# Optimization experiments

Hardware: AMD Instinct MI355X
Metric: run time of the kernel (lower is better)

## Reference

```python
import jax, jax.numpy as jnp
from jax import lax

D_MODEL = 4096
BATCH = 4
SEQ = 2048
DEPTH = 2

PLE_DIM = 256
N_BRANCHES = 3
BRANCH_WIDTH = D_MODEL // 2
GMLP_CHUNK = 128
GMLP_GROUPS = 8
SWA_HEAD_DIM = 64
SWA_Q_HEADS = BRANCH_WIDTH // SWA_HEAD_DIM
SWA_KV_HEADS = 4
SWA_WINDOW = 128
SWA_BLOCK = 128
ROT_DIM = SWA_HEAD_DIM // 4
ROPE_THETA = 500000.0
MLSTM_HEADS = 4
MLSTM_V_DIM = BRANCH_WIDTH // MLSTM_HEADS
MLSTM_QK_DIM = MLSTM_V_DIM // 2
MLSTM_CHUNK = 64
GATE_SOFTCAP = 15.0
NORM_EPS = 1e-6
NEG_INF = -1e30

SPLIT_SIZES = (
    BRANCH_WIDTH, BRANCH_WIDTH, BRANCH_WIDTH,
    SWA_Q_HEADS * SWA_HEAD_DIM, SWA_KV_HEADS * SWA_HEAD_DIM,
    SWA_KV_HEADS * SWA_HEAD_DIM, BRANCH_WIDTH,
    MLSTM_HEADS * MLSTM_QK_DIM, MLSTM_HEADS * MLSTM_QK_DIM,
    MLSTM_HEADS * MLSTM_V_DIM, MLSTM_HEADS, MLSTM_HEADS,
    BRANCH_WIDTH, BRANCH_WIDTH,
    N_BRANCHES * D_MODEL,
)
N_IN = sum(SPLIT_SIZES)


def rms_norm(x, g):
    xf = x.astype(jnp.float32)
    y = xf * lax.rsqrt(jnp.mean(xf * xf, axis=-1, keepdims=True) + NORM_EPS)
    return (y * g.astype(jnp.float32)).astype(x.dtype)


def layer_norm(x, g, b):
    xf = x.astype(jnp.float32)
    mu = jnp.mean(xf, axis=-1, keepdims=True)
    var = jnp.mean(jnp.square(xf - mu), axis=-1, keepdims=True)
    y = (xf - mu) * lax.rsqrt(var + NORM_EPS)
    return (y * g.astype(jnp.float32) + b.astype(jnp.float32)).astype(x.dtype)


def softcap(z):
    return GATE_SOFTCAP * jnp.tanh(z / GATE_SOFTCAP)


def apply_partial_rope(t, cos, sin):
    half = ROT_DIM // 2
    t1 = t[..., :half].astype(jnp.float32)
    t2 = t[..., half:ROT_DIM].astype(jnp.float32)
    rot = jnp.concatenate([t1 * cos - t2 * sin, t2 * cos + t1 * sin], axis=-1).astype(t.dtype)
    return jnp.concatenate([rot, t[..., ROT_DIM:]], axis=-1)


def gmlp_branch(u, v, ln_g, ln_b, ws, bs):
    B, S, W = v.shape
    nc = S // GMLP_CHUNK
    u = jax.nn.gelu(u, approximate=False)
    v = layer_norm(jax.nn.gelu(v, approximate=False), ln_g, ln_b)
    vg = v.reshape(B, nc, GMLP_CHUNK, GMLP_GROUPS, W // GMLP_GROUPS)
    w_causal = jnp.tril(ws)
    mixed = jnp.einsum('gts,bnsgc->bntgc', w_causal, vg) + bs.T[None, None, :, :, None]
    return u * mixed.reshape(B, S, W)


def swa_branch(q, k, v, sinks, cos, sin):
    B, S, _ = q.shape
    G = SWA_Q_HEADS // SWA_KV_HEADS
    nb = S // SWA_BLOCK
    q = apply_partial_rope(q.reshape(B, S, SWA_Q_HEADS, SWA_HEAD_DIM), cos, sin)
    k = apply_partial_rope(k.reshape(B, S, SWA_KV_HEADS, SWA_HEAD_DIM), cos, sin)
    v = v.reshape(B, S, SWA_KV_HEADS, SWA_HEAD_DIM)
    qb = q.reshape(B, nb, SWA_BLOCK, SWA_KV_HEADS, G, SWA_HEAD_DIM)

    def band(t):
        tp = jnp.pad(t, ((0, 0), (SWA_BLOCK, 0), (0, 0), (0, 0)))
        tp = tp.reshape(B, nb + 1, SWA_BLOCK, SWA_KV_HEADS, SWA_HEAD_DIM)
        return jnp.concatenate([tp[:, :-1], tp[:, 1:]], axis=2)

    kb, vb = band(k), band(v)
    s = jnp.einsum('bnqhgd,bnkhd->bnhgqk', qb, kb).astype(jnp.float32) * (SWA_HEAD_DIM ** -0.5)
    qi = jnp.arange(SWA_BLOCK)[:, None]
    kj = jnp.arange(2 * SWA_BLOCK)[None, :]
    diff = qi + SWA_BLOCK - kj
    local = (diff >= 0) & (diff < SWA_WINDOW)
    not_pad = (jnp.arange(nb)[:, None, None] > 0) | (kj >= SWA_BLOCK)[None]
    mask = local[None] & not_pad
    s = jnp.where(mask[None, :, None, None], s, NEG_INF)
    sink = sinks.astype(jnp.float32).reshape(SWA_KV_HEADS, G)[None, None, :, :, None, None]
    sink = jnp.broadcast_to(sink, s.shape[:-1] + (1,))
    probs = jax.nn.softmax(jnp.concatenate([s, sink], axis=-1), axis=-1)[..., :-1]
    o = jnp.einsum('bnhgqk,bnkhd->bnqhgd', probs.astype(v.dtype), vb)
    return o.reshape(B, S, SWA_Q_HEADS * SWA_HEAD_DIM)


def mlstm_chunkwise(q, k, v, ig, lf):
    B, S, H, dk = q.shape
    dv = v.shape[-1]
    L = MLSTM_CHUNK
    nc = S // L

    def to_chunks(t):
        if t.ndim == 4:
            return t.reshape(B, nc, L, H, t.shape[-1]).transpose(1, 0, 3, 2, 4)
        return t.reshape(B, nc, L, H).transpose(1, 0, 3, 2)

    causal = jnp.tril(jnp.ones((L, L), dtype=bool))

    def step(carry, xs):
        C, n, m = carry
        qc, kc, vc, ic, fc = xs
        b = jnp.cumsum(fc, axis=-1)
        log_d = b[..., :, None] - b[..., None, :] + ic[..., None, :]
        log_d = jnp.where(causal, log_d, NEG_INF)
        m_inter = b + m[..., None]
        m_t = jnp.maximum(m_inter, jnp.max(log_d, axis=-1))
        s = jnp.einsum('bhqd,bhkd->bhqk', qc, kc) * jnp.exp(log_d - m_t[..., None])
        a = jnp.exp(m_inter - m_t)
        num = jnp.einsum('bhqk,bhkv->bhqv', s, vc) + a[..., None] * jnp.einsum('bhqd,bhdv->bhqv', qc, C)
        den = jnp.sum(s, axis=-1) + a * jnp.einsum('bhqd,bhd->bhq', qc, n)
        h = num / jnp.maximum(jnp.abs(den), jnp.exp(-m_t))[..., None]
        g = b[..., -1]
        w_log = g[..., None] - b + ic
        m_new = jnp.maximum(g + m, jnp.max(w_log, axis=-1))
        w = jnp.exp(w_log - m_new[..., None])
        decay = jnp.exp(g + m - m_new)
        C = decay[..., None, None] * C + jnp.einsum('bhl,bhld,bhlv->bhdv', w, kc, vc)
        n = decay[..., None] * n + jnp.einsum('bhl,bhld->bhd', w, kc)
        return (C, n, m_new), h

    init = (jnp.zeros((B, H, dk, dv), jnp.float32), jnp.zeros((B, H, dk), jnp.float32),
            jnp.zeros((B, H), jnp.float32))
    _, hs = lax.scan(step, init, (to_chunks(q), to_chunks(k), to_chunks(v), to_chunks(ig), to_chunks(lf)))
    return hs.transpose(1, 0, 3, 2, 4).reshape(B, S, H, dv)


def mlstm_branch(q, k, v, i_pre, f_pre, o_pre, ib, fb, norm_g):
    B, S, _ = q.shape
    qf = q.reshape(B, S, MLSTM_HEADS, MLSTM_QK_DIM).astype(jnp.float32) * (MLSTM_QK_DIM ** -0.5)
    kf = k.reshape(B, S, MLSTM_HEADS, MLSTM_QK_DIM).astype(jnp.float32)
    vf = v.reshape(B, S, MLSTM_HEADS, MLSTM_V_DIM).astype(jnp.float32)
    ig = softcap(i_pre.astype(jnp.float32) + ib.astype(jnp.float32))
    lf = jax.nn.log_sigmoid(softcap(f_pre.astype(jnp.float32) + fb.astype(jnp.float32)))
    h = mlstm_chunkwise(qf, kf, vf, ig, lf)
    h = h * lax.rsqrt(jnp.mean(h * h, axis=-1, keepdims=True) + NORM_EPS)
    h = h.reshape(B, S, MLSTM_HEADS * MLSTM_V_DIM) * norm_g.astype(jnp.float32)
    return h.astype(o_pre.dtype) * jax.nn.sigmoid(o_pre)


def split_columns(proj):
    idx, acc = [], 0
    for sz in SPLIT_SIZES[:-1]:
        acc += sz
        idx.append(acc)
    return jnp.split(proj, idx, axis=-1)


def hybrid_layer(x, p_l, cos, sin, norm_pre, w_in, gmlp_ln_g, gmlp_ln_b, gmlp_ws, gmlp_bs,
                 attn_sinks, mlstm_ib, mlstm_fb, mlstm_norm_g, w_branch, w_out, norm_post,
                 ple_proj, ple_norm, ple_gate):
    B, S, D = x.shape
    h = rms_norm(x, norm_pre)
    proj = jnp.einsum('bsd,dn->bsn', h, w_in)
    (a_u, a_v, a_z, b_q, b_k, b_v, b_z,
     c_q, c_k, c_v, c_i, c_f, c_o, c_z, gates) = split_columns(proj)
    y_a = gmlp_branch(a_u, a_v, gmlp_ln_g, gmlp_ln_b, gmlp_ws, gmlp_bs) * jax.nn.silu(a_z)
    y_b = swa_branch(b_q, b_k, b_v, attn_sinks, cos, sin) * jax.nn.silu(b_z)
    y_c = mlstm_branch(c_q, c_k, c_v, c_i, c_f, c_o, mlstm_ib, mlstm_fb, mlstm_norm_g) * jax.nn.silu(c_z)
    ys = jnp.stack([y_a, y_b, y_c], axis=2)
    br = jnp.einsum('bsjc,jcd->bsjd', ys, w_branch)
    g = jax.nn.sigmoid(gates.reshape(B, S, N_BRANCHES, D))
    mixed = jnp.sum(g * br, axis=2)
    x = x + rms_norm(jnp.einsum('bsd,de->bse', mixed, w_out), norm_post)
    e = rms_norm(jnp.einsum('bsp,pd->bsd', p_l, ple_proj), ple_norm)
    x = x + jax.nn.sigmoid(jnp.einsum('bsd,de->bse', x, ple_gate)) * e
    return x


def setup_inputs(seed: int = 0) -> dict:
    key = jax.random.key(seed)
    ks = jax.random.split(key, 20)

    def nrm(k, shape, scale):
        return jax.random.normal(k, shape, jnp.float32) * scale

    x = nrm(ks[0], (BATCH, SEQ, D_MODEL), 1.0)
    p = nrm(ks[1], (DEPTH, BATCH, SEQ, PLE_DIM), 1.0)
    start = jax.random.randint(ks[2], (BATCH, 1), 0, 4096, dtype=jnp.int32)
    positions = start + jnp.arange(SEQ, dtype=jnp.int32)[None, :]
    norm_pre = 1.0 + nrm(ks[3], (DEPTH, D_MODEL), 0.05)
    w_in = nrm(ks[4], (DEPTH, D_MODEL, N_IN), D_MODEL ** -0.5)
    gmlp_ln_g = 1.0 + nrm(ks[5], (DEPTH, BRANCH_WIDTH), 0.05)
    gmlp_ln_b = nrm(ks[6], (DEPTH, BRANCH_WIDTH), 0.02)
    gmlp_ws = nrm(ks[7], (DEPTH, GMLP_GROUPS, GMLP_CHUNK, GMLP_CHUNK), GMLP_CHUNK ** -0.5)
    gmlp_bs = 1.0 + nrm(ks[8], (DEPTH, GMLP_GROUPS, GMLP_CHUNK), 0.05)
    attn_sinks = nrm(ks[9], (DEPTH, SWA_Q_HEADS), 0.5)
    mlstm_ib = nrm(ks[10], (DEPTH, MLSTM_HEADS), 0.1)
    mlstm_fb = jnp.linspace(3.0, 6.0, MLSTM_HEADS, dtype=jnp.float32)[None, :] + nrm(ks[11], (DEPTH, MLSTM_HEADS), 0.1)
# ... rest of the reference not shown
```

## Files before the change

kernel.hip:

```cpp
#include <hip/hip_runtime.h>
#include <cstdio>
#include <cstdint>

#define LAS __attribute__((address_space(3)))
#define GAS __attribute__((address_space(1)))
typedef unsigned short bf16_t;
typedef short bf16x8 __attribute__((ext_vector_type(8)));
typedef float f32x4 __attribute__((ext_vector_type(4)));
typedef float f32x2 __attribute__((ext_vector_type(2)));
typedef unsigned u32x4 __attribute__((ext_vector_type(4)));
typedef unsigned u32x2 __attribute__((ext_vector_type(2)));

typedef GAS float gfloat; typedef GAS bf16_t gbf16; typedef GAS int gint; typedef GAS char gchar; typedef GAS unsigned char guchar; typedef GAS unsigned gunsigned;
typedef GAS f32x4 gf32x4; typedef GAS f32x2 gf32x2; typedef GAS u32x4 gu32x4; typedef GAS u32x2 gu32x2;
constexpr int M_ROWS = 8192, SEQ = 2048, DM = 4096, BW = 2048, NLAYER = 2;
constexpr int N_IN = 31240, IF_COL = 14848;
constexpr int NT_IN = 123;
constexpr int N_IN_T = NT_IN * 256;
constexpr float NORM_EPS = 1e-6f;

__device__ __forceinline__ unsigned cvt_pk_bf16(float lo, float hi) { unsigned r; asm("v_cvt_pk_bf16_f32 %0, %1, %2" : "=v"(r) : "v"(lo), "v"(hi)); return r; }
__device__ __forceinline__ float bf_lo(unsigned w) { return __uint_as_float(w << 16); }
__device__ __forceinline__ float bf_hi(unsigned w) { return __uint_as_float(w & 0xffff0000u); }
__device__ __forceinline__ float bf1(bf16_t b) { return __uint_as_float(((unsigned)b) << 16); }
// ... 66 lines not shown
            const unsigned og = xb_add(&bar[XB_TOP], 1u);
            const unsigned tg = og / nx;
            if (og + 1u == (tg + 1u) * nx) xb_add(&bar[XB_TOPGEN], 1u);
            else XB_SPIN(xb_ld(&bar[XB_TOPGEN]) == tg, bar);
            __builtin_amdgcn_fence(__ATOMIC_ACQUIRE, "agent");
            xb_add(&bar[XB_XGEN(b.x)], 1u);
            asm volatile("s_waitcnt vmcnt(0)" ::: "memory");
        } else {
            XB_SPIN(xb_ld(&bar[XB_XGEN(b.x)]) == gen, bar);
            __builtin_amdgcn_fence(__ATOMIC_ACQUIRE, "agent");
            asm volatile("s_waitcnt vmcnt(0)" ::: "memory");
        }
    }
    __syncthreads();
}
#define EPIIN_NS 0
#define EPI_NS16 0
#define EPI_NS32 0

namespace pg8 {
constexpr int BM = 256, BK = 64, HALF = 128, HTB = HALF * BK * 2, STAGE_BYTES = 8 * HTB, NXCD = 8, WGM = 8;
__host__ __device__ __forceinline__ int lds_byte(int r, int c) { const int st = (r >> 4) * 2 + (c >> 5), rr = r & 15, cc = c & 31, ob = rr * 64 + cc * 2; return st * 1024 + (ob ^ (((ob >> 9) & 1) << 5)); }
__host__ __device__ __forceinline__ void stage_rc(int b, int& R, int& C) { const int st = b / 1024, sb = b % 1024, swz = sb ^ (((sb >> 9) & 1) << 5); R = (st >> 1) * 16 + swz / 64; C = (st & 1) * 32 + (swz % 64) / 2; }
__host__ __device__ __forceinline__ int perm32(int rho) { const int n = rho >> 4, i = rho & 15; return 8 * (i >> 2) + 4 * n + (i & 3); }

struct Unit { int pm, pn, seg; };

struct TileOrder {
    int nM, nN, nwg, G, c;
    __device__ __forceinline__ void init(int nM_, int nN_, int G_, int c_) { nM = nM_; nN = nN_; nwg = nM * nN; G = G_; c = c_; }
    __device__ __forceinline__ bool tile(int i, int& pm, int& pn) const {
        const long L = (long)i * G + c; if (L >= nwg) return false;
        int wgid = (int)L; { const int q = nwg / NXCD, r = nwg % NXCD, xcd = wgid % NXCD, off = wgid / NXCD; wgid = (xcd < r ? xcd * (q + 1) : r * (q + 1) + (xcd - r) * q) + off; }
        const int nig = WGM * nN, gid = wgid / nig, fm = gid * WGM, gsz = (nM - fm) < WGM ? (nM - fm) : WGM;
        pm = fm + ((wgid % nig) % gsz); pn = (wgid % nig) / gsz; return true;
    }
};
struct SchedPlain {
    TileOrder T; const gchar* A; const gchar* B; size_t astep, bstep;
    __device__ __forceinline__ bool next(int i, Unit& u) const { u.seg = 0; return T.tile(i, u.pm, u.pn); }
    __device__ __forceinline__ const gchar* a_ptr(const Unit& u) const { return A + (size_t)u.pm * astep; }
    __device__ __forceinline__ const gchar* b_ptr(const Unit& u) const { return B + (size_t)u.pn * bstep; }
};
struct SchedBranch {
    TileOrder T; const gchar* A; const gchar* B; size_t astep, bstep, aseg, bseg;
    __device__ __forceinline__ bool next(int i, Unit& u) const { const int t = i / 3; u.seg = i - 3 * t; return T.tile(t, u.pm, u.pn); }
    __device__ __forceinline__ const gchar* a_ptr(const Unit& u) const { return A + (size_t)u.seg * aseg + (size_t)u.pm * astep; }
    __device__ __forceinline__ const gchar* b_ptr(const Unit& u) const { return B + (size_t)u.seg * bseg + (size_t)u.pn * bstep; }
};
// ... 135 lines not shown
constexpr size_t WS_RSE = WS_RSO + (size_t)M_ROWS * 4;
constexpr size_t WS_X1B = WS_RSE + (size_t)M_ROWS * 4;
constexpr size_t WS_XSP = WS_X1B + SZ_ROWS_D;
constexpr size_t WS_END = WS_XSP + (size_t)M_ROWS * 64 * 4;
static_assert(WS_WIN % 256 == 0 && WS_XB % 256 == 0 && WS_AU % 256 == 0 && WS_G % 256 == 0 && WS_YA % 256 == 0 && WS_MIX % 256 == 0 && WS_X1B % 256 == 0, "alignment");

#ifndef EPIIN_NT
#define EPIIN_NT 0
#endif
#if EPIIN_NT
#define EPIIN_STORE(v, p) __builtin_nontemporal_store((v), (p))
#else
#define EPIIN_STORE(v, p) (*(p) = (v))
#endif
#ifndef EPI_NS16
#define EPI_NS16 16
#endif
#ifndef EPI_NS32
#define EPI_NS32 32
#endif
#ifndef EPIIN_NS
#define EPIIN_NS 16
#endif
namespace pg8 {
struct EpiIn {
    static constexpr bool PERM = true; static constexpr int NS = EPIIN_NS;
    __device__ __forceinline__ bool relax(const Unit& u) const { return u.pn < 122; }
    const gfloat* ssq; guchar* ws;
    __device__ __forceinline__ bool keep(const Unit&) const { return false; }
    __device__ __forceinline__ void operator()(f32x4 (&acc)[2][2][4][2], const Unit& u, int wr, int wc, int fr, int fq) const {
        const int pn = u.pn; const int row0 = u.pm * BM + wr * 64 + fr;
        size_t off; int ldc, t0, act; float sc = 1.f;
        if (pn < 16)       { off = WS_AU; ldc = 2048; t0 = 0; act = 6; }
        else if (pn < 24)  { off = WS_AV; ldc = 2048; t0 = 16; act = 5; }
        else if (pn < 32)  { off = WS_BQ; ldc = 2048; t0 = 24; act = 0; }
        else if (pn < 33)  { off = WS_BK; ldc = 256; t0 = 32; act = 0; }
        else if (pn < 34)  { off = WS_BV; ldc = 256; t0 = 33; act = 0; }
// ... 157 lines not shown
            }
    }
};
}

constexpr int LDS_BYTES = 147456;
constexpr int MISC_OFF = LDS_BYTES - 128;
constexpr int ARGS_OFF = LDS_BYTES - 512;
constexpr int NWAVES = 8, NTHREADS = 512;

struct Ctx {
    LAS unsigned char* lds; int tid, lane, wave, vcu, G, bx;
};

struct TrTile { const gfloat* W; const gfloat* kscale; gbf16* WT; int ldw, K; };
constexpr int TR_PER_LAYER = 7808 + 1536 + 1024 + 1024 + 64;
__device__ __forceinline__ TrTile tr_decode(int it, const gfloat* w_in, const gfloat* norm_pre, const gfloat* w_branch, const gfloat* w_out, const gfloat* ple_gate, const gfloat* ple_proj, guchar* ws) {
    const int l = it / TR_PER_LAYER; int r = it - l * TR_PER_LAYER; TrTile t; int kt, ntile;
    if (r < 7808) { kt = r / 244; ntile = r - kt * 244; const int src = ntile < 116 ? ntile * 128 : ntile * 128 + 8;
        if (ntile < 16) ntile = 2 * ntile; else if (ntile < 32) ntile = ntile + 16; else if (ntile < 48) ntile = 2 * (ntile - 32) + 1;
        else if (ntile >= 116 && ntile < 132) ntile = 116 + 2 * (ntile - 116); else if (ntile >= 132 && ntile < 148) ntile = 116 + 2 * (ntile - 132) + 1;
        t.ldw = N_IN; t.K = DM; t.W = w_in + (size_t)l * DM * N_IN + (size_t)kt * 128 * N_IN + src; t.kscale = norm_pre + l * DM + kt * 128;
        t.WT = (gbf16*)(ws + WS_WIN + (size_t)l * SZ_WIN) + (size_t)ntile * 128 * DM + kt * 128; return t; }
    r -= 7808; t.kscale = nullptr; t.ldw = DM;
    if (r < 1536) { const int j = r / 512; const int rr = r - j * 512; kt = rr / 32; ntile = rr - kt * 32; t.K = BW;
        t.W = w_branch + ((size_t)(l * 3 + j) * BW + (size_t)kt * 128) * DM + ntile * 128;
        t.WT = (gbf16*)(ws + WS_WBR + (size_t)l * SZ_WBR) + (size_t)j * DM * BW + (size_t)ntile * 128 * BW + kt * 128; return t; }
    r -= 1536;
    if (r < 2048) { const int which = r / 1024; const int rr = r - which * 1024; kt = rr / 32; ntile = rr - kt * 32; t.K = DM;
        t.W = (which ? ple_gate : w_out) + ((size_t)l * DM + (size_t)kt * 128) * DM + ntile * 128;
        t.WT = (gbf16*)(ws + (which ? WS_WPG : WS_WOUT) + (size_t)l * SZ_WSQ) + (size_t)ntile * 128 * DM + kt * 128; return t; }
    r -= 2048; kt = r / 32; ntile = r - kt * 32; t.K = 256;
    t.W = ple_proj + ((size_t)l * 256 + (size_t)kt * 128) * DM + ntile * 128;
    t.WT = (gbf16*)(ws + WS_WPP + (size_t)l * SZ_WPP) + (size_t)ntile * 128 * 256 + kt * 128; return t;
}
__device__ __forceinline__ void tr_run(const Ctx& F, int it0, int it1, int sk0, int sk1, int me, int nw, const gfloat* w_in, const gfloat* norm_pre, const gfloat* w_branch,
                                       const gfloat* w_out, const gfloat* ple_gate, const gfloat* ple_proj, guchar* ws) {
    int tid = F.tid; LAUNDER_V(tid);
    {
        constexpr int RS = 264; const int NIT = it1 - it0 - (sk1 - sk0);
        const int c4 = tid & 31, kr = tid >> 5, kc = tid & 15;
        f32x4 va[8], vb[8]; float ka[8], kb[8]; TrTile ta, tb;
#define TR_LOAD(T_, V_, K_, IT_) do { T_ = tr_decode(it0 + (IT_) + (((it0 + (IT_)) >= sk0) ? (sk1 - sk0) : 0), w_in, norm_pre, w_branch, w_out, ple_gate, ple_proj, ws); \
        _Pragma("unroll") for (int i = 0; i < 8; ++i) { V_[i] = *(const gf32x4*)(T_.W + (size_t)(i * 16 + kr) * T_.ldw + 4 * c4); K_[i] = T_.kscale ? T_.kscale[i * 16 + kr] : 1.0f; } } while (0)
#define TR_PUT(V_, K_) do { _Pragma("unroll") for (int i = 0; i < 8; ++i) { const f32x4 a = V_[i] * K_[i]; u32x2 w; w.x = cvt_pk_bf16(a[0], a[1]); w.y = cvt_pk_bf16(a[2], a[3]); \
        *(LAS u32x2*)(F.lds + (i * 16 + kr) * RS + c4 * 8) = w; } } while (0)
#define TR_GET(WT_, K_) do { _Pragma("unroll") for (int q = 0; q < 4; ++q) { const int n = 32 * q + (tid >> 4); const LAS bf16_t* s = (const LAS bf16_t*)(F.lds + (8 * kc) * RS + 2 * n); unsigned e[8]; \
        _Pragma("unroll") for (int j = 0; j < 8; ++j) e[j] = s[j * (RS / 2)]; \
        u32x4 o; o.x = e[0] | (e[1] << 16); o.y = e[2] | (e[3] << 16); o.z = e[4] | (e[5] << 16); o.w = e[6] | (e[7] << 16); \
        *(gu32x4*)(WT_ + (size_t)n * K_ + 8 * kc) = o; } } while (0)
        int it = me;
        if (it < NIT) TR_LOAD(ta, va, ka, it);
        if (it + nw < NIT) TR_LOAD(tb, vb, kb, it + nw);
        while (it < NIT) {
            { TR_PUT(va, ka); __syncthreads(); gbf16* wt = ta.WT; const int kk = ta.K;
              if (it + 2 * nw < NIT) TR_LOAD(ta, va, ka, it + 2 * nw);
              TR_GET(wt, kk); __syncthreads(); }
            it += nw; if (it >= NIT) break;
            { TR_PUT(vb, kb); __syncthreads(); gbf16* wt = tb.WT; const int kk = tb.K;
              if (it + 2 * nw < NIT) TR_LOAD(tb, vb, kb, it + 2 * nw);
              TR_GET(wt, kk); __syncthreads(); }
            it += nw;
        }
#undef TR_LOAD
#undef TR_PUT
#undef TR_GET
    }
}
constexpr int TR_DEFER0 = TR_PER_LAYER + 7808 + 1536, TR_DEFER1 = TR_DEFER0 + 2048;
__device__ __forceinline__ void p0_prologue(const Ctx& F, const gfloat* x, const gfloat* p, const gint* positions, const gfloat* norm_pre, const gfloat* w_in, const gfloat* w_branch,
                                            const gfloat* w_out, const gfloat* ple_gate, const gfloat* ple_proj, guchar* ws) {
    int tid = F.tid; LAUNDER_V(tid);
    tr_run(F, 0, NLAYER * TR_PER_LAYER, TR_DEFER0, TR_DEFER1, F.vcu, F.G, w_in, norm_pre, w_branch, w_out, ple_gate, ple_proj, ws);
    const int gt = F.vcu * NTHREADS + tid, NGT = F.G * NTHREADS;
    for (int i = gt; i < NLAYER * 256 * DM; i += NGT) { const int l = i / (256 * DM), rr = (i / DM) & 255, k = i & (DM - 1);
        float val = 0.f; if (rr < 8) val = w_in[(size_t)l * DM * N_IN + (size_t)k * N_IN + IF_COL + rr] * norm_pre[l * DM + k];
        ((gbf16*)(ws + WS_WIN + (size_t)l * SZ_WIN))[(size_t)(122 * 256 + rr) * DM + k] = (bf16_t)(cvt_pk_bf16(val, 0.f) & 0xffffu); }
    for (int i = gt; i < NLAYER * M_ROWS * 256 / 4; i += NGT) { const f32x4 a = ((const gf32x4*)p)[i]; u32x2 w; w.x = cvt_pk_bf16(a[0], a[1]); w.y = cvt_pk_bf16(a[2], a[3]); ((gu32x2*)(ws + WS_PB))[i] = w; }
    for (int i = gt; i < M_ROWS * 8; i += NGT) { const int row = i >> 3, j = i & 7; const float inv = powf(500000.0f, -(float)j * 0.125f); const float ang = (float)positions[row] * inv;
        gfloat* cs = (gfloat*)(ws + WS_CS) + (size_t)row * 16; cs[j] = cosf(ang); cs[8 + j] = sinf(ang); }
    { const int gw = F.vcu * NWAVES + F.wave, NGW = F.G * NWAVES;
      for (int m = gw; m < M_ROWS; m += NGW) { const gf32x4* xr = (const gf32x4*)(x + (size_t)m * DM) + F.lane; gu32x2* o = (gu32x2*)(ws + WS_XB + (size_t)m * DM * 2) + F.lane; float s = 0.f;
#pragma unroll
          for (int j = 0; j < 16; ++j) { const f32x4 a = xr[64 * j]; s += (a[0] * a[0] + a[1] * a[1]) + (a[2] * a[2] + a[3] * a[3]); u32x2 w; w.x = cvt_pk_bf16(a[0], a[1]); w.y = cvt_pk_bf16(a[2], a[3]); o[64 * j] = w; }
// ... 47 lines not shown
#pragma unroll
        for (int ks = 0; ks < 4; ++ks) if (ks <= n8 / 2) {
            const bf16x8 bfr = *(const LAS bf16x8*)(F.lds + GM_WL + (16 * n8 + r16) * GM_RS + ks * 64 + q4 * 16);
#pragma unroll
            for (int m = 0; m < 2; ++m) acc[m][n8] = MFMA16(af[m][ks], bfr, acc[m][n8]); }
#pragma unroll
    for (int n8 = 0; n8 < 8; ++n8) { const int t = 16 * n8 + r16; const float bsv = bsp[g * 128 + t]; const size_t ro = (size_t)(row0 + t) * BW + c0 + 32 * w + 4 * q4;
#pragma unroll
        for (int m = 0; m < 2; ++m) { const u32x2 ub = *(const gu32x2*)(AU + ro + 16 * m);
            const f32x4 a = acc[m][n8] + bsv; f32x4 y;
            y[0] = a[0] * bf_lo(ub.x); y[1] = a[1] * bf_hi(ub.x); y[2] = a[2] * bf_lo(ub.y); y[3] = a[3] * bf_hi(ub.y);
            *(gu32x2*)(YA + ro + 16 * m) = pack4(y); } }
    __syncthreads();
}

constexpr int SW_KL = 0, SW_VT = 36864, SW_QL = 70656, SW_RS = 144, SW_VS = 528;
__device__ __forceinline__ void rope8(const u32x4 a, const u32x4 bq, const gfloat* cs, float scale, u32x4& o1, u32x4& o2) {
    const f32x4 c0 = *(const gf32x4*)cs, c1 = *(const gf32x4*)(cs + 4), s0 = *(const gf32x4*)(cs + 8), s1 = *(const gf32x4*)(cs + 12);
    const float t1[8] = {bf_lo(a.x), bf_hi(a.x), bf_lo(a.y), bf_hi(a.y), bf_lo(a.z), bf_hi(a.z), bf_lo(a.w), bf_hi(a.w)};
    const float t2[8] = {bf_lo(bq.x), bf_hi(bq.x), bf_lo(bq.y), bf_hi(bq.y), bf_lo(bq.z), bf_hi(bq.z), bf_lo(bq.w), bf_hi(bq.w)};
    const float cc[8] = {c0[0], c0[1], c0[2], c0[3], c1[0], c1[1], c1[2], c1[3]}, ss[8] = {s0[0], s0[1], s0[2], s0[3], s1[0], s1[1], s1[2], s1[3]};
    float r1[8], r2[8];
#pragma unroll
    for (int i = 0; i < 8; ++i) { r1[i] = (t1[i] * cc[i] - t2[i] * ss[i]) * scale; r2[i] = (t2[i] * cc[i] + t1[i] * ss[i]) * scale; }
    o1 = (u32x4){cvt_pk_bf16(r1[0], r1[1]), cvt_pk_bf16(r1[2], r1[3]), cvt_pk_bf16(r1[4], r1[5]), cvt_pk_bf16(r1[6], r1[7])};
    o2 = (u32x4){cvt_pk_bf16(r2[0], r2[1]), cvt_pk_bf16(r2[2], r2[3]), cvt_pk_bf16(r2[4], r2[5]), cvt_pk_bf16(r2[6], r2[7])};
}
__device__ __forceinline__ u32x4 scale8(const u32x4 a, float sc) {
    return (u32x4){cvt_pk_bf16(bf_lo(a.x) * sc, bf_hi(a.x) * sc), cvt_pk_bf16(bf_lo(a.y) * sc, bf_hi(a.y) * sc), cvt_pk_bf16(bf_lo(a.z) * sc, bf_hi(a.z) * sc), cvt_pk_bf16(bf_lo(a.w) * sc, bf_hi(a.w) * sc)};
}
__device__ __forceinline__ void swa_unit(const Ctx& F, int b, int n, int hk, guchar* ws, const gfloat* sinks) {
// ... 3 lines not shown
    gbf16* YB = (gbf16*)(ws + WS_YA) + (size_t)M_ROWS * BW; const gfloat* CS = (const gfloat*)(ws + WS_CS);
#pragma unroll
    for (int k = 0; k < 4; ++k) { const int item = tid + 512 * k, key = item >> 3, ch = item & 7; const bool pad = (n == 0 && key < 128);
        if (ch == 1) continue;
        const gbf16* src = BK + (size_t)(kr0 + key) * 256 + hk * 64;
        LAS unsigned char* dst = F.lds + SW_KL + key * SW_RS;
        if (pad) { *(LAS u32x4*)(dst + ch * 16) = (u32x4){0u, 0u, 0u, 0u}; if (ch == 0) *(LAS u32x4*)(dst + 16) = (u32x4){0u, 0u, 0u, 0u}; }
        else if (ch == 0) { u32x4 o1, o2; rope8(*(const gu32x4*)src, *(const gu32x4*)(src + 8), CS + (size_t)(kr0 + key) * 16, 1.0f, o1, o2); *(LAS u32x4*)dst = o1; *(LAS u32x4*)(dst + 16) = o2; }
        else *(LAS u32x4*)(dst + ch * 16) = *(const gu32x4*)(src + 8 * ch); }
#pragma unroll
    for (int k = 0; k < 4; ++k) { const int item = tid + 512 * k, key = item & 255, ch = item >> 8; const bool pad = (n == 0 && key < 128);
        u32x4 raw = {0u, 0u, 0u, 0u}; if (!pad) raw = *(const gu32x4*)(BV + (size_t)(kr0 + key) * 256 + hk * 64 + 8 * ch);
        const unsigned e[4] = {raw.x, raw.y, raw.z, raw.w};
#pragma unroll
        for (int i = 0; i < 8; ++i) *(LAS bf16_t*)(F.lds + SW_VT + (8 * ch + i) * SW_VS + 2 * key) = (bf16_t)((e[i >> 1] >> ((i & 1) * 16)) & 0xffffu); }
    for (int hi = 0; hi < 8; ++hi) {
        const int hq = hk * 8 + hi;
#pragma unroll
        for (int k = 0; k < 2; ++k) { const int item = tid + 512 * k, qr = item >> 3, ch = item & 7;
            if (ch == 1) continue;
            const gbf16* src = BQ + (size_t)(r0 + qr) * BW + hq * 64; LAS unsigned char* dst = F.lds + SW_QL + qr * SW_RS;
            if (ch == 0) { u32x4 o1, o2; rope8(*(const gu32x4*)src, *(const gu32x4*)(src + 8), CS + (size_t)(r0 + qr) * 16, 0.125f, o1, o2); *(LAS u32x4*)dst = o1; *(LAS u32x4*)(dst + 16) = o2; }
            else *(LAS u32x4*)(dst + ch * 16) = scale8(*(const gu32x4*)(src + 8 * ch), 0.125f); }
        __syncthreads();
        bf16x8 bq[2];
#pragma unroll
        for (int ks = 0; ks < 2; ++ks) bq[ks] = *(const LAS bf16x8*)(F.lds + SW_QL + (16 * w + r16) * SW_RS + ks * 64 + q4 * 16);
        f32x4 s[16];
#pragma unroll
        for (int kt = 0; kt < 16; ++kt) { s[kt] = (f32x4){0.f, 0.f, 0.f, 0.f};
#pragma unroll
            for (int ks = 0; ks < 2; ++ks) { const bf16x8 a = *(const LAS bf16x8*)(F.lds + SW_KL + (16 * kt + r16) * SW_RS + ks * 64 + q4 * 16); s[kt] = MFMA16(a, bq[ks], s[kt]); } }
        const int qi = 16 * w + r16; const float sink = sinks[hq]; float mx = sink;
#pragma unroll
        for (int kt = 0; kt < 16; ++kt)
#pragma unroll
            for (int e = 0; e < 4; ++e) { const int kj = 16 * kt + 4 * q4 + e; const bool valid = (kj > qi) && (kj <= qi + 128) && (n > 0 || kj >= 128);
                s[kt][e] = valid ? s[kt][e] : -1e30f; mx = fmaxf(mx, s[kt][e]); }
        mx = fmaxf(mx, __shfl_xor(mx, 16)); mx = fmaxf(mx, __shfl_xor(mx, 32));
        float sum = 0.f;
#pragma unroll
        for (int kt = 0; kt < 16; ++kt)
#pragma unroll
            for (int e = 0; e < 4; ++e) { const float pv = (s[kt][e] > -1e29f) ? __expf(s[kt][e] - mx) : 0.f; s[kt][e] = pv; sum += pv; }
        sum += __shfl_xor(sum, 16); sum += __shfl_xor(sum, 32); sum += __expf(sink - mx);
        const float inv = 1.0f / sum;
        f32x4 o[4];
#pragma unroll
        for (int dt = 0; dt < 4; ++dt) o[dt] = (f32x4){0.f, 0.f, 0.f, 0.f};
#pragma unroll
        for (int kk = 0; kk < 8; ++kk) { const bf16x8 pf = mk_frag(pack4(s[2 * kk]), pack4(s[2 * kk + 1]));
#pragma unroll
            for (int dt = 0; dt < 4; ++dt) { const LAS unsigned char* vp = F.lds + SW_VT + (16 * dt + r16) * SW_VS + (32 * kk + 4 * q4) * 2;
                const bf16x8 a = mk_frag(*(const LAS u32x2*)vp, *(const LAS u32x2*)(vp + 32)); o[dt] = MFMA16(a, pf, o[dt]); } }
        const size_t ro = (size_t)(r0 + qi) * BW + hq * 64 + 4 * q4;
#pragma unroll
        for (int dt = 0; dt < 4; ++dt) { const u32x2 zb = *(const gu32x2*)(BZ + ro + 16 * dt); f32x4 y;
            y[0] = o[dt][0] * inv * bf_lo(zb.x); y[1] = o[dt][1] * inv * bf_hi(zb.x); y[2] = o[dt][2] * inv * bf_lo(zb.y); y[3] = o[dt][3] * inv * bf_hi(zb.y);
            *(gu32x2*)(YB + ro + 16 * dt) = pack4(y); }
        __syncthreads();
    }
}

#ifndef ML_R1A
#define ML_R1A 1
#endif
#ifndef ML_R1B
#define ML_R1B 1
#endif
#ifndef ML_RWR
#define ML_RWR 1
#endif
constexpr int ML_QL = 0, ML_KA = 33792, ML_KB = 67584, ML_VT = 101376, ML_VW = 105984, ML_VW2 = 110736, ML_CT = 115488, ML_X = 132912, ML_GATE = 142128, ML_GSZ = 1344, ML_RS = 528, ML_TS = 144;
static_assert(ML_GATE + 2 * ML_GSZ <= ARGS_OFF, "mLSTM LDS map");
typedef short s16x4 __attribute__((ext_vector_type(4)));
__device__ __forceinline__ bf16x8 tr_frag8(const LAS unsigned char* img, int rs, int row0, int col0, int r16) {
// ... 189 lines not shown
    for (int m = gw; m < M_ROWS; m += NGW) {
        const float so = wave_sum(((const gfloat*)(ws + WS_OUTP))[(size_t)m * 64 + lane]), se = wave_sum(((const gfloat*)(ws + WS_ERP))[(size_t)m * 64 + lane]);
        const float rso = rsqrtf(so * (1.0f / DM) + NORM_EPS), rse = rsqrtf(se * (1.0f / DM) + NORM_EPS);
        if (lane == 0) { ((gfloat*)(ws + WS_RSO))[m] = rso; ((gfloat*)(ws + WS_RSE))[m] = rse; }
#pragma unroll
        for (int it = 0; it < 8; ++it) { const int c = (it * 64 + lane) * 8; const size_t o = (size_t)m * DM + c;
            const u32x4 xb = *(const gu32x4*)(XB + o), ob = *(const gu32x4*)(OUT + o); const f32x4 n0 = *(const gf32x4*)(npost + c), n1 = *(const gf32x4*)(npost + c + 4); u32x4 y;
            y.x = cvt_pk_bf16(bf_lo(xb.x) + bf_lo(ob.x) * rso * n0[0], bf_hi(xb.x) + bf_hi(ob.x) * rso * n0[1]);
            y.y = cvt_pk_bf16(bf_lo(xb.y) + bf_lo(ob.y) * rso * n0[2], bf_hi(xb.y) + bf_hi(ob.y) * rso * n0[3]);
            y.z = cvt_pk_bf16(bf_lo(xb.z) + bf_lo(ob.z) * rso * n1[0], bf_hi(xb.z) + bf_hi(ob.z) * rso * n1[1]);
            y.w = cvt_pk_bf16(bf_lo(xb.w) + bf_lo(ob.w) * rso * n1[2], bf_hi(xb.w) + bf_hi(ob.w) * rso * n1[3]);
            *(gu32x4*)(X1B + o) = y; }
    }
}

#ifndef REP_P0
#define REP_P0 1
#endif
#ifndef REP_P1
#define REP_P1 1
#endif
#ifndef REP_ML
#define REP_ML 1
#endif
#ifndef REP_SW
#define REP_SW 1
#endif
#ifndef REP_GM
#define REP_GM 1
#endif
// ... 31 lines not shown

    if (F.tid < 19) ((LAS unsigned long long*)(F.lds + ARGS_OFF))[F.tid] = (unsigned long long)args.in[F.tid];
    if (F.tid == 19) ((LAS unsigned long long*)(F.lds + ARGS_OFF))[19] = (unsigned long long)args.out;
    __syncthreads();
#define ARGP(T, i) ((T)arg_ld(F.lds, (i)))

#define FL() ({ Ctx f_ = F; LAUNDER_S(f_.lds); LAUNDER_S(f_.wave); LAUNDER_S(f_.vcu); LAUNDER_S(f_.G); LAUNDER_S(f_.bx); f_; })
#ifndef SKIP_P0
    for (int rep_ = 0; rep_ < REP_P0; ++rep_) { const Ctx Fp = FL(); guchar* ws = WSL(); p0_prologue(FL(), ARGP(const gfloat*, 0), ARGP(const gfloat*, 1), ARGP(const gint*, 2), ARGP(const gfloat*, 3), ARGP(const gfloat*, 4), ARGP(const gfloat*, 13), ARGP(const gfloat*, 14), ARGP(const gfloat*, 18), ARGP(const gfloat*, 16), ws); }
#endif
    for (int rb_ = 0; rb_ < REP_BAR; ++rb_) xcd_barrier(bar);

    for (int l = 0; l < NLAYER; ++l) {
        const gfloat* xin = l == 0 ? ARGP(const gfloat*, 0) : (const gfloat*)ARGP(gfloat*, 19);
#ifndef SKIP_P1
        for (int rep_ = 0; rep_ < REP_P1; ++rep_) { const Ctx Fp = FL(); guchar* ws = WSL(); const gfloat* ssq = l == 0 ? (const gfloat*)(ws + WS_SSQ0) : (const gfloat*)(ws + WS_CTL + CTL_SSQ1); pg8::SchedPlain S; S.T.init(M_ROWS / 256, NT_IN, Fp.G, Fp.bx); S.A = (const gchar*)(ws + WS_XB); S.B = (const gchar*)(ws + WS_WIN + (size_t)l * SZ_WIN);
          S.astep = (size_t)256 * DM * 2; S.bstep = (size_t)256 * DM * 2;
          pg8::EpiIn E{ssq, ws};
          pg8::gemm_phase<pg8::EpiIn, pg8::SchedPlain>(Fp.lds, DM, DM, DM, S, E); }
#ifdef PROBE_P1CHEAP
        { const Ctx Fp = FL(); guchar* ws = WSL(); pg8::SchedPlain S; S.T.init(M_ROWS / 256, NT_IN, Fp.G, Fp.bx); S.A = (const gchar*)(ws + WS_XB); S.B = (const gchar*)(ws + WS_WIN + (size_t)l * SZ_WIN);
          S.astep = (size_t)256 * DM * 2; S.bstep = (size_t)256 * DM * 2;
          pg8::EpiSq E{(gbf16*)(ws + WS_END), (gfloat*)(ws + WS_END + (size_t)M_ROWS * 31488 * 2)};
          pg8::gemm_phase<pg8::EpiSq, pg8::SchedPlain>(Fp.lds, DM, DM, DM, S, E); }
#endif
        { const Ctx Fq = FL(); const int nwg_ = (M_ROWS / 256) * NT_IN, rem_ = nwg_ % Fq.G;
          if (rem_ == 0 || Fq.bx >= rem_) { const int me = rem_ ? Fq.bx - rem_ : Fq.bx, nw = rem_ ? Fq.G - rem_ : Fq.G;
            { const Ctx Fp = FL(); guchar* ws = WSL(); pg8::SchedPlain S; S.T.init(M_ROWS / 256, DM / 256, nw, me); S.A = (const gchar*)(ws + WS_PB + (size_t)l * M_ROWS * 256 * 2); S.B = (const gchar*)(ws + WS_WPP + (size_t)l * SZ_WPP);
              S.astep = (size_t)256 * 256 * 2; S.bstep = (size_t)256 * 256 * 2;
              pg8::EpiSq E{(gbf16*)(ws + WS_ERAW), (gfloat*)(ws + WS_ERP)};
              pg8::gemm_phase<pg8::EpiSq, pg8::SchedPlain>(Fp.lds, 256, 256, 256, S, E); }
// ... 89 lines not shown
```

Before: 6.273 ms.

## Retune GEMM grouping, widen weight-transpose tiles, prefetch SWA queries, trim masked key tiles

Changes the GEMM tile-group width from 8 to 4 and makes it a per-scheduler parameter. The weight transpose/convert prologue now handles 256-row K tiles per item, halving the item count. The sliding-window attention loop double-buffers the next head's rotary-scaled Q in LDS so its global loads overlap compute and one barrier per head is removed. It also computes only the 9 key tiles a wave's window can reach instead of all 16. The epilogue NS defaults move to where they are defined. Risks include higher register pressure from 16-entry transpose buffers and extra LDS for the second Q buffer.

```diff
diff --git a/kernel.hip b/kernel.hip
--- a/kernel.hip
+++ b/kernel.hip
@@ -104,12 +104,12 @@
     }
     __syncthreads();
 }
-#define EPIIN_NS 0
-#define EPI_NS16 0
-#define EPI_NS32 0
-
+
+#ifndef WGM_DEFAULT
+#define WGM_DEFAULT 4
+#endif
 namespace pg8 {
-constexpr int BM = 256, BK = 64, HALF = 128, HTB = HALF * BK * 2, STAGE_BYTES = 8 * HTB, NXCD = 8, WGM = 8;
+constexpr int BM = 256, BK = 64, HALF = 128, HTB = HALF * BK * 2, STAGE_BYTES = 8 * HTB, NXCD = 8, WGM = WGM_DEFAULT;
 __host__ __device__ __forceinline__ int lds_byte(int r, int c) { const int st = (r >> 4) * 2 + (c >> 5), rr = r & 15, cc = c & 31, ob = rr * 64 + cc * 2; return st * 1024 + (ob ^ (((ob >> 9) & 1) << 5)); }
 __host__ __device__ __forceinline__ void stage_rc(int b, int& R, int& C) { const int st = b / 1024, sb = b % 1024, swz = sb ^ (((sb >> 9) & 1) << 5); R = (st >> 1) * 16 + swz / 64; C = (st & 1) * 32 + (swz % 64) / 2; }
 __host__ __device__ __forceinline__ int perm32(int rho) { const int n = rho >> 4, i = rho & 15; return 8 * (i >> 2) + 4 * n + (i & 3); }
@@ -117,12 +117,12 @@
 struct Unit { int pm, pn, seg; };
 
 struct TileOrder {
-    int nM, nN, nwg, G, c;
-    __device__ __forceinline__ void init(int nM_, int nN_, int G_, int c_) { nM = nM_; nN = nN_; nwg = nM * nN; G = G_; c = c_; }
+    int nM, nN, nwg, G, c, wgm;
+    __device__ __forceinline__ void init(int nM_, int nN_, int G_, int c_, int wgm_ = WGM) { nM = nM_; nN = nN_; nwg = nM * nN; G = G_; c = c_; wgm = wgm_; }
     __device__ __forceinline__ bool tile(int i, int& pm, int& pn) const {
         const long L = (long)i * G + c; if (L >= nwg) return false;
         int wgid = (int)L; { const int q = nwg / NXCD, r = nwg % NXCD, xcd = wgid % NXCD, off = wgid / NXCD; wgid = (xcd < r ? xcd * (q + 1) : r * (q + 1) + (xcd - r) * q) + off; }
-        const int nig = WGM * nN, gid = wgid / nig, fm = gid * WGM, gsz = (nM - fm) < WGM ? (nM - fm) : WGM;
+        const int nig = wgm * nN, gid = wgid / nig, fm = gid * wgm, gsz = (nM - fm) < wgm ? (nM - fm) : wgm;
         pm = fm + ((wgid % nig) % gsz); pn = (wgid % nig) / gsz; return true;
     }
 };
@@ -288,13 +288,13 @@
 #define EPIIN_STORE(v, p) (*(p) = (v))
 #endif
 #ifndef EPI_NS16
-#define EPI_NS16 16
+#define EPI_NS16 0
 #endif
 #ifndef EPI_NS32
-#define EPI_NS32 32
+#define EPI_NS32 0
 #endif
 #ifndef EPIIN_NS
-#define EPIIN_NS 16
+#define EPIIN_NS 0
 #endif
 namespace pg8 {
 struct EpiIn {
@@ -482,25 +482,25 @@
 };
 
 struct TrTile { const gfloat* W; const gfloat* kscale; gbf16* WT; int ldw, K; };
-constexpr int TR_PER_LAYER = 7808 + 1536 + 1024 + 1024 + 64;
+constexpr int TR_PER_LAYER = 3904 + 768 + 512 + 512 + 32;
 __device__ __forceinline__ TrTile tr_decode(int it, const gfloat* w_in, const gfloat* norm_pre, const gfloat* w_branch, const gfloat* w_out, const gfloat* ple_gate, const gfloat* ple_proj, guchar* ws) {
     const int l = it / TR_PER_LAYER; int r = it - l * TR_PER_LAYER; TrTile t; int kt, ntile;
-    if (r < 7808) { kt = r / 244; ntile = r - kt * 244; const int src = ntile < 116 ? ntile * 128 : ntile * 128 + 8;
+    if (r < 3904) { kt = r / 244; ntile = r - kt * 244; const int src = ntile < 116 ? ntile * 128 : ntile * 128 + 8;
         if (ntile < 16) ntile = 2 * ntile; else if (ntile < 32) ntile = ntile + 16; else if (ntile < 48) ntile = 2 * (ntile - 32) + 1;
         else if (ntile >= 116 && ntile < 132) ntile = 116 + 2 * (ntile - 116); else if (ntile >= 132 && ntile < 148) ntile = 116 + 2 * (ntile - 132) + 1;
-        t.ldw = N_IN; t.K = DM; t.W = w_in + (size_t)l * DM * N_IN + (size_t)kt * 128 * N_IN + src; t.kscale = norm_pre + l * DM + kt * 128;
-        t.WT = (gbf16*)(ws + WS_WIN + (size_t)l * SZ_WIN) + (size_t)ntile * 128 * DM + kt * 128; return t; }
-    r -= 7808; t.kscale = nullptr; t.ldw = DM;
-    if (r < 1536) { const int j = r / 512; const int rr = r - j * 512; kt = rr / 32; ntile = rr - kt * 32; t.K = BW;
-        t.W = w_branch + ((size_t)(l * 3 + j) * BW + (size_t)kt * 128) * DM + ntile * 128;
-        t.WT = (gbf16*)(ws + WS_WBR + (size_t)l * SZ_WBR) + (size_t)j * DM * BW + (size_t)ntile * 128 * BW + kt * 128; return t; }
-    r -= 1536;
-    if (r < 2048) { const int which = r / 1024; const int rr = r - which * 1024; kt = rr / 32; ntile = rr - kt * 32; t.K = DM;
-        t.W = (which ? ple_gate : w_out) + ((size_t)l * DM + (size_t)kt * 128) * DM + ntile * 128;
-        t.WT = (gbf16*)(ws + (which ? WS_WPG : WS_WOUT) + (size_t)l * SZ_WSQ) + (size_t)ntile * 128 * DM + kt * 128; return t; }
-    r -= 2048; kt = r / 32; ntile = r - kt * 32; t.K = 256;
-    t.W = ple_proj + ((size_t)l * 256 + (size_t)kt * 128) * DM + ntile * 128;
-    t.WT = (gbf16*)(ws + WS_WPP + (size_t)l * SZ_WPP) + (size_t)ntile * 128 * 256 + kt * 128; return t;
+        t.ldw = N_IN; t.K = DM; t.W = w_in + (size_t)l * DM * N_IN + (size_t)kt * 256 * N_IN + src; t.kscale = norm_pre + l * DM + kt * 256;
+        t.WT = (gbf16*)(ws + WS_WIN + (size_t)l * SZ_WIN) + (size_t)ntile * 128 * DM + kt * 256; return t; }
+    r -= 3904; t.kscale = nullptr; t.ldw = DM;
+    if (r < 768) { const int j = r / 256; const int rr = r - j * 256; kt = rr / 32; ntile = rr - kt * 32; t.K = BW;
+        t.W = w_branch + ((size_t)(l * 3 + j) * BW + (size_t)kt * 256) * DM + ntile * 128;
+        t.WT = (gbf16*)(ws + WS_WBR + (size_t)l * SZ_WBR) + (size_t)j * DM * BW + (size_t)ntile * 128 * BW + kt * 256; return t; }
+    r -= 768;
+    if (r < 1024) { const int which = r / 512; const int rr = r - which * 512; kt = rr / 32; ntile = rr - kt * 32; t.K = DM;
+        t.W = (which ? ple_gate : w_out) + ((size_t)l * DM + (size_t)kt * 256) * DM + ntile * 128;
+        t.WT = (gbf16*)(ws + (which ? WS_WPG : WS_WOUT) + (size_t)l * SZ_WSQ) + (size_t)ntile * 128 * DM + kt * 256; return t; }
+    r -= 1024; kt = r / 32; ntile = r - kt * 32; t.K = 256;
+    t.W = ple_proj + ((size_t)l * 256 + (size_t)kt * 256) * DM + ntile * 128;
+    t.WT = (gbf16*)(ws + WS_WPP + (size_t)l * SZ_WPP) + (size_t)ntile * 128 * 256 + kt * 256; return t;
 }
 __device__ __forceinline__ void tr_run(const Ctx& F, int it0, int it1, int sk0, int sk1, int me, int nw, const gfloat* w_in, const gfloat* norm_pre, const gfloat* w_branch,
                                        const gfloat* w_out, const gfloat* ple_gate, const gfloat* ple_proj, guchar* ws) {
@@ -508,15 +508,16 @@
     {
         constexpr int RS = 264; const int NIT = it1 - it0 - (sk1 - sk0);
         const int c4 = tid & 31, kr = tid >> 5, kc = tid & 15;
-        f32x4 va[8], vb[8]; float ka[8], kb[8]; TrTile ta, tb;
+        f32x4 va[16], vb[16]; float ka[16], kb[16]; TrTile ta, tb;
 #define TR_LOAD(T_, V_, K_, IT_) do { T_ = tr_decode(it0 + (IT_) + (((it0 + (IT_)) >= sk0) ? (sk1 - sk0) : 0), w_in, norm_pre, w_branch, w_out, ple_gate, ple_proj, ws); \
-        _Pragma("unroll") for (int i = 0; i < 8; ++i) { V_[i] = *(const gf32x4*)(T_.W + (size_t)(i * 16 + kr) * T_.ldw + 4 * c4); K_[i] = T_.kscale ? T_.kscale[i * 16 + kr] : 1.0f; } } while (0)
-#define TR_PUT(V_, K_) do { _Pragma("unroll") for (int i = 0; i < 8; ++i) { const f32x4 a = V_[i] * K_[i]; u32x2 w; w.x = cvt_pk_bf16(a[0], a[1]); w.y = cvt_pk_bf16(a[2], a[3]); \
+        _Pragma("unroll") for (int i = 0; i < 16; ++i) { V_[i] = *(const gf32x4*)(T_.W + (size_t)(i * 16 + kr) * T_.ldw + 4 * c4); K_[i] = T_.kscale ? T_.kscale[i * 16 + kr] : 1.0f; } } while (0)
+#define TR_PUT(V_, K_) do { _Pragma("unroll") for (int i = 0; i < 16; ++i) { const f32x4 a = V_[i] * K_[i]; u32x2 w; w.x = cvt_pk_bf16(a[0], a[1]); w.y = cvt_pk_bf16(a[2], a[3]); \
         *(LAS u32x2*)(F.lds + (i * 16 + kr) * RS + c4 * 8) = w; } } while (0)
-#define TR_GET(WT_, K_) do { _Pragma("unroll") for (int q = 0; q < 4; ++q) { const int n = 32 * q + (tid >> 4); const LAS bf16_t* s = (const LAS bf16_t*)(F.lds + (8 * kc) * RS + 2 * n); unsigned e[8]; \
+#define TR_GET(WT_, K_) do { _Pragma("unroll") for (int q = 0; q < 4; ++q) _Pragma("unroll") for (int hh = 0; hh < 2; ++hh) { const int n = 32 * q + (tid >> 4), kq = kc + 16 * hh; \
+        const LAS bf16_t* s = (const LAS bf16_t*)(F.lds + (8 * kq) * RS + 2 * n); unsigned e[8]; \
         _Pragma("unroll") for (int j = 0; j < 8; ++j) e[j] = s[j * (RS / 2)]; \
         u32x4 o; o.x = e[0] | (e[1] << 16); o.y = e[2] | (e[3] << 16); o.z = e[4] | (e[5] << 16); o.w = e[6] | (e[7] << 16); \
-        *(gu32x4*)(WT_ + (size_t)n * K_ + 8 * kc) = o; } } while (0)
+        *(gu32x4*)(WT_ + (size_t)n * K_ + 8 * kq) = o; } } while (0)
         int it = me;
         if (it < NIT) TR_LOAD(ta, va, ka, it);
         if (it + nw < NIT) TR_LOAD(tb, vb, kb, it + nw);
@@ -535,7 +536,7 @@
 #undef TR_GET
     }
 }
-constexpr int TR_DEFER0 = TR_PER_LAYER + 7808 + 1536, TR_DEFER1 = TR_DEFER0 + 2048;
+constexpr int TR_DEFER0 = TR_PER_LAYER + 3904 + 768, TR_DEFER1 = TR_DEFER0 + 1024;
 __device__ __forceinline__ void p0_prologue(const Ctx& F, const gfloat* x, const gfloat* p, const gint* positions, const gfloat* norm_pre, const gfloat* w_in, const gfloat* w_branch,
                                             const gfloat* w_out, const gfloat* ple_gate, const gfloat* ple_proj, guchar* ws) {
     int tid = F.tid; LAUNDER_V(tid);
@@ -613,7 +614,7 @@
     __syncthreads();
 }
 
-constexpr int SW_KL = 0, SW_VT = 36864, SW_QL = 70656, SW_RS = 144, SW_VS = 528;
+constexpr int SW_KL = 0, SW_VT = 36864, SW_QL = 70656, SW_QL2 = 89088, SW_RS = 144, SW_VS = 528;
 __device__ __forceinline__ void rope8(const u32x4 a, const u32x4 bq, const gfloat* cs, float scale, u32x4& o1, u32x4& o2) {
     const f32x4 c0 = *(const gf32x4*)cs, c1 = *(const gf32x4*)(cs + 4), s0 = *(const gf32x4*)(cs + 8), s1 = *(const gf32x4*)(cs + 12);
     const float t1[8] = {bf_lo(a.x), bf_hi(a.x), bf_lo(a.y), bf_hi(a.y), bf_lo(a.z), bf_hi(a.z), bf_lo(a.w), bf_hi(a.w)};
@@ -647,52 +648,60 @@
         const unsigned e[4] = {raw.x, raw.y, raw.z, raw.w};
 #pragma unroll
         for (int i = 0; i < 8; ++i) *(LAS bf16_t*)(F.lds + SW_VT + (8 * ch + i) * SW_VS + 2 * key) = (bf16_t)((e[i >> 1] >> ((i & 1) * 16)) & 0xffffu); }
+    u32x4 qa[2], qb[2];
+#define SW_QLOAD(hq_) do { _Pragma("unroll") for (int k_ = 0; k_ < 2; ++k_) { const int it_ = tid + 512 * k_, qr_ = it_ >> 3, ch_ = it_ & 7; const gbf16* src_ = BQ + (size_t)(r0 + qr_) * BW + (hq_) * 64; \
+        qa[k_] = (u32x4){0u, 0u, 0u, 0u}; qb[k_] = (u32x4){0u, 0u, 0u, 0u}; \
+        if (ch_ == 0) { qa[k_] = *(const gu32x4*)src_; qb[k_] = *(const gu32x4*)(src_ + 8); } else if (ch_ != 1) qa[k_] = *(const gu32x4*)(src_ + 8 * ch_); } } while (0)
+#define SW_QWRITE(buf_) do { _Pragma("unroll") for (int k_ = 0; k_ < 2; ++k_) { const int it_ = tid + 512 * k_, qr_ = it_ >> 3, ch_ = it_ & 7; LAS unsigned char* dst_ = F.lds + (buf_) + qr_ * SW_RS; \
+        if (ch_ == 0) { u32x4 o1_, o2_; rope8(qa[k_], qb[k_], CS + (size_t)(r0 + qr_) * 16, 0.125f, o1_, o2_); *(LAS u32x4*)dst_ = o1_; *(LAS u32x4*)(dst_ + 16) = o2_; } \
+        else if (ch_ != 1) *(LAS u32x4*)(dst_ + ch_ * 16) = scale8(qa[k_], 0.125f); } } while (0)
+    SW_QLOAD(hk * 8); SW_QWRITE(SW_QL);
+    __syncthreads();
     for (int hi = 0; hi < 8; ++hi) {
-        const int hq = hk * 8 + hi;
-#pragma unroll
-        for (int k = 0; k < 2; ++k) { const int item = tid + 512 * k, qr = item >> 3, ch = item & 7;
-            if (ch == 1) continue;
-            const gbf16* src = BQ + (size_t)(r0 + qr) * BW + hq * 64; LAS unsigned char* dst = F.lds + SW_QL + qr * SW_RS;
-            if (ch == 0) { u32x4 o1, o2; rope8(*(const gu32x4*)src, *(const gu32x4*)(src + 8), CS + (size_t)(r0 + qr) * 16, 0.125f, o1, o2); *(LAS u32x4*)dst = o1; *(LAS u32x4*)(dst + 16) = o2; }
-            else *(LAS u32x4*)(dst + ch * 16) = scale8(*(const gu32x4*)(src + 8 * ch), 0.125f); }
-        __syncthreads();
+        const int hq = hk * 8 + hi; const int qcur = (hi & 1) ? SW_QL2 : SW_QL, qnxt = (hi & 1) ? SW_QL : SW_QL2;
+        if (hi < 7) SW_QLOAD(hq + 1);
         bf16x8 bq[2];
 #pragma unroll
-        for (int ks = 0; ks < 2; ++ks) bq[ks] = *(const LAS bf16x8*)(F.lds + SW_QL + (16 * w + r16) * SW_RS + ks * 64 + q4 * 16);
-        f32x4 s[16];
-#pragma unroll
-        for (int kt = 0; kt < 16; ++kt) { s[kt] = (f32x4){0.f, 0.f, 0.f, 0.f};
-#pragma unroll
-            for (int ks = 0; ks < 2; ++ks) { const bf16x8 a = *(const LAS bf16x8*)(F.lds + SW_KL + (16 * kt + r16) * SW_RS + ks * 64 + q4 * 16); s[kt] = MFMA16(a, bq[ks], s[kt]); } }
+        for (int ks = 0; ks < 2; ++ks) bq[ks] = *(const LAS bf16x8*)(F.lds + qcur + (16 * w + r16) * SW_RS + ks * 64 + q4 * 16);
+        f32x4 s[10];
+#pragma unroll
+        for (int j = 0; j < 9; ++j) { s[j] = (f32x4){0.f, 0.f, 0.f, 0.f};
+#pragma unroll
+            for (int ks = 0; ks < 2; ++ks) { const bf16x8 a = *(const LAS bf16x8*)(F.lds + SW_KL + (16 * (w + j) + r16) * SW_RS + ks * 64 + q4 * 16); s[j] = MFMA16(a, bq[ks], s[j]); } }
+        s[9] = (f32x4){0.f, 0.f, 0.f, 0.f};
         const int qi = 16 * w + r16; const float sink = sinks[hq]; float mx = sink;
 #pragma unroll
-        for (int kt = 0; kt < 16; ++kt)
-#pragma unroll
-            for (int e = 0; e < 4; ++e) { const int kj = 16 * kt + 4 * q4 + e; const bool valid = (kj > qi) && (kj <= qi + 128) && (n > 0 || kj >= 128);
-                s[kt][e] = valid ? s[kt][e] : -1e30f; mx = fmaxf(mx, s[kt][e]); }
+        for (int j = 0; j < 9; ++j)
+#pragma unroll
+            for (int e = 0; e < 4; ++e) { const int kj = 16 * (w + j) + 4 * q4 + e; const bool valid = (kj > qi) && (kj <= qi + 128) && (n > 0 || kj >= 128);
+                s[j][e] = valid ? s[j][e] : -1e30f; mx = fmaxf(mx, s[j][e]); }
         mx = fmaxf(mx, __shfl_xor(mx, 16)); mx = fmaxf(mx, __shfl_xor(mx, 32));
         float sum = 0.f;
 #pragma unroll
-        for (int kt = 0; kt < 16; ++kt)
-#pragma unroll
-            for (int e = 0; e < 4; ++e) { const float pv = (s[kt][e] > -1e29f) ? __expf(s[kt][e] - mx) : 0.f; s[kt][e] = pv; sum += pv; }
+        for (int j = 0; j < 9; ++j)
+#pragma unroll
+            for (int e = 0; e < 4; ++e) { const float pv = (s[j][e] > -1e29f) ? __expf(s[j][e] - mx) : 0.f; s[j][e] = pv; sum += pv; }
         sum += __shfl_xor(sum, 16); sum += __shfl_xor(sum, 32); sum += __expf(sink - mx);
         const float inv = 1.0f / sum;
         f32x4 o[4];
 #pragma unroll
         for (int dt = 0; dt < 4; ++dt) o[dt] = (f32x4){0.f, 0.f, 0.f, 0.f};
 #pragma unroll
-        for (int kk = 0; kk < 8; ++kk) { const bf16x8 pf = mk_frag(pack4(s[2 * kk]), pack4(s[2 * kk + 1]));
-#pragma unroll
-            for (int dt = 0; dt < 4; ++dt) { const LAS unsigned char* vp = F.lds + SW_VT + (16 * dt + r16) * SW_VS + (32 * kk + 4 * q4) * 2;
-                const bf16x8 a = mk_frag(*(const LAS u32x2*)vp, *(const LAS u32x2*)(vp + 32)); o[dt] = MFMA16(a, pf, o[dt]); } }
+        for (int kk = 0; kk < 5; ++kk) { const bf16x8 pf = mk_frag(pack4(s[2 * kk]), pack4(s[2 * kk + 1]));
+            const int t0 = w + 2 * kk, t1 = (w + 2 * kk + 1) > 15 ? 15 : (w + 2 * kk + 1);
+#pragma unroll
+            for (int dt = 0; dt < 4; ++dt) { const LAS unsigned char* vrow = F.lds + SW_VT + (16 * dt + r16) * SW_VS + (4 * q4) * 2;
+                const bf16x8 a = mk_frag(*(const LAS u32x2*)(vrow + 32 * t0), *(const LAS u32x2*)(vrow + 32 * t1)); o[dt] = MFMA16(a, pf, o[dt]); } }
         const size_t ro = (size_t)(r0 + qi) * BW + hq * 64 + 4 * q4;
 #pragma unroll
         for (int dt = 0; dt < 4; ++dt) { const u32x2 zb = *(const gu32x2*)(BZ + ro + 16 * dt); f32x4 y;
             y[0] = o[dt][0] * inv * bf_lo(zb.x); y[1] = o[dt][1] * inv * bf_hi(zb.x); y[2] = o[dt][2] * inv * bf_lo(zb.y); y[3] = o[dt][3] * inv * bf_hi(zb.y);
             *(gu32x2*)(YB + ro + 16 * dt) = pack4(y); }
+        if (hi < 7) SW_QWRITE(qnxt);
         __syncthreads();
     }
+#undef SW_QLOAD
+#undef SW_QWRITE
 }
 
 #ifndef ML_R1A
@@ -912,6 +921,9 @@
     }
 }
 
+#ifndef P1_WGM
+#define P1_WGM 4
+#endif
 #ifndef REP_P0
 #define REP_P0 1
 #endif
@@ -973,7 +985,7 @@
     for (int l = 0; l < NLAYER; ++l) {
         const gfloat* xin = l == 0 ? ARGP(const gfloat*, 0) : (const gfloat*)ARGP(gfloat*, 19);
 #ifndef SKIP_P1
-        for (int rep_ = 0; rep_ < REP_P1; ++rep_) { const Ctx Fp = FL(); guchar* ws = WSL(); const gfloat* ssq = l == 0 ? (const gfloat*)(ws + WS_SSQ0) : (const gfloat*)(ws + WS_CTL + CTL_SSQ1); pg8::SchedPlain S; S.T.init(M_ROWS / 256, NT_IN, Fp.G, Fp.bx); S.A = (const gchar*)(ws + WS_XB); S.B = (const gchar*)(ws + WS_WIN + (size_t)l * SZ_WIN);
+        for (int rep_ = 0; rep_ < REP_P1; ++rep_) { const Ctx Fp = FL(); guchar* ws = WSL(); const gfloat* ssq = l == 0 ? (const gfloat*)(ws + WS_SSQ0) : (const gfloat*)(ws + WS_CTL + CTL_SSQ1); pg8::SchedPlain S; S.T.init(M_ROWS / 256, NT_IN, Fp.G, Fp.bx, P1_WGM); S.A = (const gchar*)(ws + WS_XB); S.B = (const gchar*)(ws + WS_WIN + (size_t)l * SZ_WIN);
           S.astep = (size_t)256 * DM * 2; S.bstep = (size_t)256 * DM * 2;
           pg8::EpiIn E{ssq, ws};
           pg8::gemm_phase<pg8::EpiIn, pg8::SchedPlain>(Fp.lds, DM, DM, DM, S, E); }
```

New measurement: 6.197 ms. Within noise of the previous version (-1.2%).
